# Kernel optimization log

Hardware: AMD Instinct MI355X
Metric: run time of the kernel (lower is better)

The kernel has to match this reference:

```python
"""Hybrid bidirectional encoder trunk with Hymba-style parallel head groups.

Each of the DEPTH layers applies:
  one combined input projection of the (post-normalised) residual stream whose columns are
  partitioned into a bidirectional chunkwise mLSTM head group and a multi-head latent
  attention (MLA) head group -> per-group transforms -> concat -> one output projection
  -> DeepNorm post-LayerNorm -> gated MLP with a centred depthwise conv (ConvFFN)
  -> DeepNorm post-LayerNorm.
16 learned meta tokens are prepended to every sequence and dropped from the outputs.

Inputs : x_prompt (BATCH, SEQ, D_MODEL), x_sample (DEC_BATCH, DEC_SEQ, D_MODEL), weights.
Outputs: (y_prompt (BATCH, SEQ, D_MODEL), y_sample (DEC_BATCH, DEC_SEQ, D_MODEL)).
"""
import jax, jax.numpy as jnp
from jax import lax

D_MODEL = 2048
BATCH = 4
SEQ = 4096
DEPTH = 4
DEC_BATCH = 8
DEC_SEQ = 4096

N_META = 16
ML_HEADS = 4
ML_HEAD_DIM = 256
ML_WIDTH = ML_HEADS * ML_HEAD_DIM
ML_CHUNK = 64
META_PAD = ML_CHUNK - N_META
N_GATES = 4 * ML_HEADS
I_GATE_BIAS = 0.0
F_GATE_BIAS = 3.0
MLA_HEADS = 8
Q_LORA = 512
KV_LORA = 256
QK_NOPE = 128
QK_ROPE = 64
V_HEAD = 128
MLA_WIDTH = MLA_HEADS * V_HEAD
ROPE_THETA = 10000.0
ATTN_BLOCK = 128
MIX_WIDTH = ML_WIDTH + MLA_WIDTH
IN_COLS = 4 * ML_WIDTH + N_GATES + Q_LORA + KV_LORA + QK_ROPE
IN_SPLITS = (ML_WIDTH, 2 * ML_WIDTH, 3 * ML_WIDTH, 4 * ML_WIDTH,
             4 * ML_WIDTH + N_GATES,
             4 * ML_WIDTH + N_GATES + Q_LORA,
             4 * ML_WIDTH + N_GATES + Q_LORA + KV_LORA)
D_FF = 5632
CONV_W = 3
ALPHA = (2 * DEPTH) ** 0.25
BETA = (8 * DEPTH) ** -0.25
EPS = 1e-5
NEG = -1e30


def _layer_norm(x, g, b):
    xf = x.astype(jnp.float32)
    mu = jnp.mean(xf, axis=-1, keepdims=True)
    var = jnp.mean(jnp.square(xf - mu), axis=-1, keepdims=True)
    y = (xf - mu) * lax.rsqrt(var + EPS) * g.astype(jnp.float32) + b.astype(jnp.float32)
    return y.astype(x.dtype)


def _rms_norm(x, g):
    xf = x.astype(jnp.float32)
    y = xf * lax.rsqrt(jnp.mean(jnp.square(xf), axis=-1, keepdims=True) + EPS) * g.astype(jnp.float32)
    return y.astype(x.dtype)


def _rope_tables(seqlen):
    inv_freq = ROPE_THETA ** (-jnp.arange(0, QK_ROPE, 2, dtype=jnp.float32) / QK_ROPE)
    ang = jnp.arange(seqlen, dtype=jnp.float32)[:, None] * inv_freq[None, :]
    return jnp.cos(ang), jnp.sin(ang)


def _rope(x, cos, sin):
    half = QK_ROPE // 2
    xf = x.astype(jnp.float32)
    x1, x2 = xf[..., :half], xf[..., half:]
    return jnp.concatenate([x1 * cos - x2 * sin, x1 * sin + x2 * cos], axis=-1).astype(x.dtype)


def _mlstm_scan(q, k, v, log_i, log_f):
    bsz, nh, plen, dh = q.shape
    n_chunks = plen // ML_CHUNK

    def to_chunks(a):
        a = a.reshape(a.shape[:2] + (n_chunks, ML_CHUNK) + a.shape[3:])
        return jnp.moveaxis(a, 2, 0)

    lower = jnp.tril(jnp.ones((ML_CHUNK, ML_CHUNK), dtype=bool))

    def step(carry, inp):
        c_state, n_state, m_state = carry
        qc, kc, vc, lic, lfc = inp
        b = jnp.cumsum(lfc, axis=-1)
        d_mat = b[..., :, None] - b[..., None, :] + lic[..., None, :]
        d_mat = jnp.where(lower, d_mat, -jnp.inf)
        m_inter = b + m_state[..., None]
        m_t = jnp.maximum(m_inter, jnp.max(d_mat, axis=-1))
        w_inter = jnp.exp(m_inter - m_t)
        s = jnp.einsum('bhtd,bhsd->bhts', qc, kc) * jnp.exp(d_mat - m_t[..., None])
        num = (w_inter[..., None] * jnp.einsum('bhtd,bhde->bhte', qc, c_state)
               + jnp.einsum('bhts,bhse->bhte', s, vc))
        den = w_inter * jnp.einsum('bhtd,bhd->bht', qc, n_state) + jnp.sum(s, axis=-1)
        h = num / jnp.maximum(jnp.abs(den), jnp.exp(-m_t))[..., None]
        b_last = b[..., -1]
        g = b_last[..., None] - b + lic
        m_new = jnp.maximum(b_last + m_state, jnp.max(g, axis=-1))
        a = jnp.exp(b_last + m_state - m_new)
        w = jnp.exp(g - m_new[..., None])
        c_new = a[..., None, None] * c_state + jnp.einsum('bhs,bhsd,bhse->bhde', w, kc, vc)
        n_new = a[..., None] * n_state + jnp.einsum('bhs,bhsd->bhd', w, kc)
        return (c_new, n_new, m_new), h

    init = (jnp.zeros((bsz, nh, dh, dh), jnp.float32),
            jnp.zeros((bsz, nh, dh), jnp.float32),
            jnp.zeros((bsz, nh), jnp.float32))
    _, h = lax.scan(step, init, (to_chunks(q), to_chunks(k), to_chunks(v),
                                 to_chunks(log_i), to_chunks(log_f)))
    return jnp.moveaxis(h, 0, 2).reshape(bsz, nh, plen, dh)


def _mlstm_group(u_q, u_k, u_v, u_o, u_gate, b_gate, norm_g):
    bsz, seqlen, _ = u_q.shape
    f32 = jnp.float32

    def heads(a):
        return a.astype(f32).reshape(bsz, seqlen, ML_HEADS, ML_HEAD_DIM).transpose(0, 2, 1, 3)

    def pad(a, value=0.0):
        widths = ((0, 0), (0, 0), (META_PAD, 0)) + ((0, 0),) * (a.ndim - 3)
        return jnp.pad(a, widths, constant_values=value)

    def flip(a):
        return jnp.flip(a, axis=2)

    q = pad(heads(u_q))
    k = pad(heads(u_k) * ML_HEAD_DIM ** -0.5)
    v = pad(heads(u_v))
    gates = (u_gate.astype(f32) + b_gate.astype(f32)).transpose(0, 2, 1)
    i_fw, f_fw, i_bw, f_bw = jnp.split(gates, 4, axis=1)
    h_fw = _mlstm_scan(q, k, v, pad(i_fw, NEG), pad(jax.nn.log_sigmoid(f_fw)))
    h_bw = flip(_mlstm_scan(flip(q), flip(k), flip(v),
                            flip(pad(i_bw, NEG)), flip(pad(jax.nn.log_sigmoid(f_bw)))))
    h = (h_fw + h_bw)[:, :, META_PAD:]
    mu = jnp.mean(h, axis=-1, keepdims=True)
    var = jnp.mean(jnp.square(h - mu), axis=-1, keepdims=True)
    h = (h - mu) * lax.rsqrt(var + EPS) * norm_g.astype(f32).reshape(ML_HEADS, 1, ML_HEAD_DIM)
    h = h.transpose(0, 2, 1, 3).reshape(bsz, seqlen, ML_WIDTH)
    return (jax.nn.sigmoid(u_o.astype(f32)) * h).astype(u_o.dtype)


def _mla_group(u_dq, u_dkv, u_kr, q_norm_g, kv_norm_g, w_uq, w_ukv, cos, sin):
    bsz, seqlen, _ = u_dq.shape
    q = (_rms_norm(u_dq, q_norm_g) @ w_uq).reshape(bsz, seqlen, MLA_HEADS, QK_NOPE + QK_ROPE)
    q_nope = q[..., :QK_NOPE]
    q_rope = _rope(q[..., QK_NOPE:], cos[:, None, :], sin[:, None, :])
    kv = (_rms_norm(u_dkv, kv_norm_g) @ w_ukv).reshape(bsz, seqlen, MLA_HEADS, QK_NOPE + V_HEAD)
    k_nope, v = kv[..., :QK_NOPE], kv[..., QK_NOPE:]
    k_rope = _rope(u_kr, cos, sin)
    scale = (QK_NOPE + QK_ROPE) ** -0.5

    def attend(blk):
        qn, qr = blk
        s = (jnp.einsum('bthd,bshd->bhts', qn, k_nope)
             + jnp.einsum('bthd,bsd->bhts', qr, k_rope))
        p = jax.nn.softmax(s.astype(jnp.float32) * scale, axis=-1).astype(v.dtype)
        return jnp.einsum('bhts,bshd->bthd', p, v)

    o_meta = attend((q_nope[:, :N_META], q_rope[:, :N_META]))
    n_real = seqlen - N_META
    n_blocks = n_real // ATTN_BLOCK

    def to_blocks(a):
        a = a[:, N_META:].reshape((bsz, n_blocks, ATTN_BLOCK) + a.shape[2:])
        return jnp.moveaxis(a, 1, 0)

    o_real = lax.map(attend, (to_blocks(q_nope), to_blocks(q_rope)))
    o_real = jnp.moveaxis(o_real, 0, 1).reshape(bsz, n_real, MLA_HEADS, V_HEAD)
    return jnp.concatenate([o_meta, o_real], axis=1).reshape(bsz, seqlen, MLA_WIDTH)


def _dwconv(g, w, b):
    seqlen = g.shape[1]
    half = CONV_W // 2
    gp = jnp.pad(g, ((0, 0), (half, half), (0, 0)))
    out = gp[:, 0:seqlen] * w[0]
    for j in range(1, CONV_W):
        out = out + gp[:, j:j + seqlen] * w[j]
    return out + b


def _layer(h, cos, sin, w_in, b_gate, ml_norm_g, q_norm_g, kv_norm_g, w_uq, w_ukv, w_out,
           ln1_g, ln1_b, w_up, conv_w, conv_b, w_down, ln2_g, ln2_b):
    u = h @ w_in
    u_q, u_k, u_v, u_o, u_gate, u_dq, u_dkv, u_kr = jnp.split(u, IN_SPLITS, axis=-1)
    mix = jnp.concatenate([
        _mlstm_group(u_q, u_k, u_v, u_o, u_gate, b_gate, ml_norm_g),
        _mla_group(u_dq, u_dkv, u_kr, q_norm_g, kv_norm_g, w_uq, w_ukv, cos, sin),
    ], axis=-1) @ w_out
    h = _layer_norm(ALPHA * h + mix, ln1_g, ln1_b)
    gate, val = jnp.split(h @ w_up, 2, axis=-1)
    ffn = (jax.nn.silu(_dwconv(gate, conv_w, conv_b)) * val) @ w_down
    return _layer_norm(ALPHA * h + ffn, ln2_g, ln2_b)


def _trunk(x, meta_tokens, params):
    bsz = x.shape[0]
    meta = jnp.broadcast_to(meta_tokens.astype(x.dtype)[None], (bsz, N_META, D_MODEL))
    h = jnp.concatenate([meta, x], axis=1)
    cos, sin = _rope_tables(h.shape[1])
    for l in range(DEPTH):
        h = _layer(h, cos, sin, *[p[l] for p in params])
    return h[:, N_META:]


def setup_inputs(seed: int = 0) -> dict:
    key = jax.random.key(seed)
    ks = jax.random.split(key, 24)

    def nrm(k, shape, scale):
        return jax.random.normal(k, shape, jnp.float32) * scale

    gate_offset = jnp.repeat(jnp.array([I_GATE_BIAS, F_GATE_BIAS, I_GATE_BIAS, F_GATE_BIAS],
                                       jnp.float32), ML_HEADS)
    return {
        'x_prompt': nrm(ks[0], (BATCH, SEQ, D_MODEL), 1.0),
        'x_sample': nrm(ks[1], (DEC_BATCH, DEC_SEQ, D_MODEL), 1.0),
        'meta_tokens': nrm(ks[2], (N_META, D_MODEL), 1.0),
        'w_in': nrm(ks[3], (DEPTH, D_MODEL, IN_COLS), D_MODEL ** -0.5),
        'b_gates': gate_offset + nrm(ks[4], (DEPTH, N_GATES), 0.1),
        'ml_norm_g': 1.0 + nrm(ks[5], (DEPTH, ML_WIDTH), 0.02),
        'q_norm_g': 1.0 + nrm(ks[6], (DEPTH, Q_LORA), 0.02),
        'kv_norm_g': 1.0 + nrm(ks[7], (DEPTH, KV_LORA), 0.02),
        'w_uq': nrm(ks[8], (DEPTH, Q_LORA, MLA_HEADS * (QK_NOPE + QK_ROPE)), Q_LORA ** -0.5),
        'w_ukv': nrm(ks[9], (DEPTH, KV_LORA, MLA_HEADS * (QK_NOPE + V_HEAD)), KV_LORA ** -0.5),
        'w_out': nrm(ks[10], (DEPTH, MIX_WIDTH, D_MODEL), MIX_WIDTH ** -0.5 * BETA),
        'ln1_g': 1.0 + nrm(ks[11], (DEPTH, D_MODEL), 0.02),
        'ln1_b': nrm(ks[12], (DEPTH, D_MODEL), 0.02),
        'w_up': nrm(ks[13], (DEPTH, D_MODEL, 2 * D_FF), D_MODEL ** -0.5),
        'conv_w': nrm(ks[14], (DEPTH, CONV_W, D_FF), CONV_W ** -0.5),
        'conv_b': nrm(ks[15], (DEPTH, D_FF), 0.02),
        'w_down': nrm(ks[16], (DEPTH, D_FF, D_MODEL), D_FF ** -0.5 * BETA),
        'ln2_g': 1.0 + nrm(ks[17], (DEPTH, D_MODEL), 0.02),
        'ln2_b': nrm(ks[18], (DEPTH, D_MODEL), 0.02),
    }


def reference(x_prompt, x_sample, meta_tokens, w_in, b_gates, ml_norm_g, q_norm_g, kv_norm_g,
              w_uq, w_ukv, w_out, ln1_g, ln1_b, w_up, conv_w, conv_b, w_down, ln2_g, ln2_b):
    params = (w_in, b_gates, ml_norm_g, q_norm_g, kv_norm_g, w_uq, w_ukv, w_out,
              ln1_g, ln1_b, w_up, conv_w, conv_b, w_down, ln2_g, ln2_b)
    y_prompt = _trunk(x_prompt, meta_tokens, params)
    y_sample = _trunk(x_sample, meta_tokens, params)
    return (y_prompt, y_sample)
```

## Files before the change

kernel.hip:

```cpp
#include <hip/hip_runtime.h>
#include <cstdio>
#include <cstdint>

#define LAS __attribute__((address_space(3)))
#define GAS __attribute__((address_space(1)))
typedef float f32x2 __attribute__((ext_vector_type(2)));
typedef float f32x8 __attribute__((ext_vector_type(8)));
typedef float f32x16 __attribute__((ext_vector_type(16)));
typedef unsigned u32x2 __attribute__((ext_vector_type(2)));
typedef short s16x4 __attribute__((ext_vector_type(4)));
typedef __bf16 bf16x2v __attribute__((ext_vector_type(2)));

constexpr int DM = 2048, NSEQ = 12, LREAL = 4096, NMETA = 16, DEPTH = 4;
constexpr int NMAIN = NSEQ * LREAL;
constexpr int MROW0 = NMAIN;
constexpr int NTOK = NMAIN + NSEQ * NMETA;
constexpr int NPAN = 193, TP = NPAN * 256;
constexpr int PMETA = 192;
constexpr int INC = 4944, NIN = 5120;
constexpr int DFF = 5632, NUP = 2 * DFF;
constexpr int MLW = 1024, NQ = 1536, NKV = 2048;
constexpr float ALPHA = 1.681792830507429f;
constexpr float EPS = 1e-5f;
constexpr float NEGBIG = -1e30f;

constexpr size_t MiB = 1u << 20;
constexpr size_t WS_CTL = 0, CTL_BYTES = 1 * MiB;
constexpr size_t WS_COS = 1 * MiB;
constexpr size_t WS_SIN = WS_COS + (size_t)4112 * 32 * 4;
constexpr size_t WS_PAR = 2 * MiB + 128 * 1024;
constexpr int PO_BG = 0, PO_MLG = PO_BG + DEPTH * 16, PO_QG = PO_MLG + DEPTH * 1024, PO_KVG = PO_QG + DEPTH * 512, PO_L1G = PO_KVG + DEPTH * 256, PO_L1B = PO_L1G + DEPTH * 2048,
              PO_CW = PO_L1B + DEPTH * 2048, PO_CB = PO_CW + DEPTH * 3 * 5632, PO_L2G = PO_CB + DEPTH * 5632, PO_L2B = PO_L2G + DEPTH * 2048, PO_ONE = PO_L2B + DEPTH * 2048, PO_ZERO = PO_ONE + 2048, PO_END = PO_ZERO + 2048;
static_assert(WS_PAR + (size_t)PO_END * 4 <= 3 * MiB && WS_PAR >= 1 * MiB + 2 * 4112 * 32 * 4, "PAR block placement");
constexpr size_t WS_WIN = 3 * MiB;
constexpr size_t WS_WUQ = WS_WIN + (size_t)NIN * DM * 2;
constexpr size_t WS_WUKV = WS_WUQ + (size_t)NQ * 512 * 2;
constexpr size_t WS_WOUT = WS_WUKV + (size_t)NKV * 256 * 2;
constexpr size_t WS_WUP = WS_WOUT + (size_t)DM * DM * 2;
constexpr size_t WS_WDN = WS_WUP + (size_t)NUP * DM * 2;
constexpr size_t WS_STAT1 = WS_WDN + (size_t)DM * DFF * 2;
constexpr size_t WS_STAT2 = WS_CTL + 512 * 1024;
constexpr size_t WS_H = 100 * MiB;
constexpr size_t WS_PART = WS_H + 208 * MiB;
static_assert((size_t)NMAIN * DM * 2 <= 208 * MiB && 208 * MiB + (size_t)11 * 256 * DM * 4 <= (size_t)NMAIN * DM * 4, "PART sits between the bf16 rows and the f32 meta rows of H");
constexpr size_t WS_HB = WS_H + (size_t)TP * DM * 4;
constexpr size_t WS_R = WS_HB + (size_t)TP * DM * 2;
constexpr size_t WS_UQKVO = WS_R;
constexpr size_t WS_UDQ = WS_UQKVO + (size_t)TP * 4096 * 2;
constexpr size_t WS_UDKV = WS_UDQ + (size_t)TP * 512 * 2;
constexpr size_t WS_GATES = WS_UDKV + (size_t)TP * 256 * 2;
constexpr size_t WS_MKV = WS_GATES + (size_t)TP * 16 * 4;
constexpr size_t WS_KR = WS_MKV + (size_t)TP * NKV * 2;
constexpr size_t WS_RSTD = WS_KR + (size_t)TP * 64 * 2;
constexpr size_t WS_END_A = WS_RSTD + (size_t)TP * 2 * 4;
constexpr size_t WS_ACT = WS_R;
constexpr size_t WS_END_B = WS_ACT + (size_t)TP * DFF * 2;
constexpr size_t WS_NEED = (WS_END_A > WS_END_B ? WS_END_A : WS_END_B);
static_assert(WS_STAT1 + (size_t)TP * 8 <= WS_H && WS_STAT2 + (size_t)TP * 8 <= WS_CTL + CTL_BYTES, "weights and row statistics fit below H");
constexpr size_t DO_HSUM = 0;
constexpr size_t DO_MQ = DO_HSUM + (size_t)TP * MLW * 4;
constexpr size_t DO_GP = 340 * MiB;
constexpr size_t DO_SIDE = 0;
constexpr size_t DO_GVM = 32 * MiB;
static_assert(DO_MQ + (size_t)TP * NQ * 2 <= DO_GP && DO_GP + (size_t)96 * 65 * 200 * 4 <= (size_t)NMAIN * DM * 4 && (size_t)192 * 6 * DFF * 4 <= DO_GVM && DO_GVM + (size_t)256 * NUP * 2 <= (size_t)NMAIN * DM * 4, "d_out scratch fits");
constexpr int CW_BAR = 4096;

constexpr int RING_BYTES = 131072;
constexpr int MISC_OFF = RING_BYTES;
constexpr int LDS_BYTES = 147456;
constexpr int GRID = 256;

__device__ __forceinline__ int pos_of_row(int row) { return row < NMAIN ? NMETA + (row & (LREAL - 1)) : ((row - NMAIN) & (NMETA - 1)); }
__device__ __forceinline__ unsigned pk2(float lo, float hi) { f32x2 v = {lo, hi}; return __builtin_bit_cast(unsigned, __builtin_convertvector(v, bf16x2v)); }
__device__ __forceinline__ float bf_lo(unsigned w) { return __uint_as_float(w << 16); }
__device__ __forceinline__ float bf_hi(unsigned w) { return __uint_as_float(w & 0xffff0000u); }
typedef _Float16 f16x2v __attribute__((ext_vector_type(2)));
__device__ __forceinline__ unsigned pk2h(float lo, float hi) { f32x2 v = {lo, hi}; return __builtin_bit_cast(unsigned, __builtin_convertvector(v, f16x2v)); }
__device__ __forceinline__ float hf_lo(unsigned w) { return (float)__builtin_bit_cast(f16x2v, w)[0]; }
__device__ __forceinline__ float hf_hi(unsigned w) { return (float)__builtin_bit_cast(f16x2v, w)[1]; }
__device__ __forceinline__ float wave_sum(float v) {
#pragma unroll
    for (int o = 1; o < 64; o <<= 1) v += __shfl_xor(v, o);
    return v;
}
__device__ __forceinline__ float wave_max(float v) {
#pragma unroll
    for (int o = 1; o < 64; o <<= 1) v = fmaxf(v, __shfl_xor(v, o));
    return v;
}
namespace pg8 {
#define PG8_LAS __attribute__((address_space(3)))
typedef unsigned short bf16_t;
typedef short bf16x8 __attribute__((ext_vector_type(8)));
typedef float f32x4 __attribute__((ext_vector_type(4)));
typedef unsigned u32x4 __attribute__((ext_vector_type(4)));
constexpr int BM = 256, BK = 64, HALF = 128, HTB = HALF * BK * 2  , STAGE_BYTES = 8 * HTB, NXCD = 8, WGM = 4;

// ... 412 lines not shown

typedef unsigned short bf16_t;
typedef short bf16x8 __attribute__((ext_vector_type(8)));
typedef float f32x4 __attribute__((ext_vector_type(4)));
typedef unsigned u32x4 __attribute__((ext_vector_type(4)));
#define LDS_WAIT() asm volatile("s_waitcnt lgkmcnt(0)" ::: "memory")

struct Params {
    const float* in[19];
};
struct Frame {
    LAS unsigned char* lds;
    int tid, lane, wave, G, bx, vcu, gw, ngw;
};
__device__ __forceinline__ const float* uptr(const LAS unsigned long long* t, int k) {
    const unsigned long long v = t[k]; const unsigned lo = __builtin_amdgcn_readfirstlane((unsigned)v), hi = __builtin_amdgcn_readfirstlane((unsigned)(v >> 32));
    return (const float*)(const GAS float*)(((unsigned long long)hi << 32) | lo); }

template <class CMap>
__device__ __forceinline__ void transpose_load(float (&v)[32], const float* W, int Nsrc, const float* ks, int kb, int nb, int lane, CMap cmap) {
    const int k0 = 64 * kb, n0 = 32 * nb; const int sc = cmap(n0 + (lane & 31));
#pragma unroll
    for (int i = 0; i < 32; ++i) { const int kk = 2 * i + (lane >> 5); float x = 0.f; if (sc >= 0) x = W[(size_t)(k0 + kk) * Nsrc + sc]; if (ks) x *= ks[k0 + kk]; v[i] = x; }
}
__device__ __forceinline__ void transpose_store(const float (&v)[32], int K, bf16_t* WT, LAS float* scr, int kb, int nb, int lane) {
    const int k0 = 64 * kb, n0 = 32 * nb;
#pragma unroll
    for (int i = 0; i < 32; ++i) scr[(2 * i + (lane >> 5)) * 33 + (lane & 31)] = v[i];
    LDS_WAIT(); asm volatile("" ::: "memory");
    const int c = lane & 7;
#pragma unroll
    for (int j = 0; j < 4; ++j) { const int n = (lane >> 3) + 8 * j; const LAS float* s = scr + (8 * c) * 33 + n;
        u32x4 o; o.x = pk2(s[0 * 33], s[1 * 33]); o.y = pk2(s[2 * 33], s[3 * 33]); o.z = pk2(s[4 * 33], s[5 * 33]); o.w = pk2(s[6 * 33], s[7 * 33]);
        *(u32x4*)(WT + (size_t)(n0 + n) * K + k0 + 8 * c) = o; }
    LDS_WAIT(); asm volatile("" ::: "memory");
}
template <class CMap>
__device__ __forceinline__ void transpose_matrix(const Frame& F, const float* W, int K, int Nsrc, int Ndst, bf16_t* WT, const float* ks, LAS float* scr, CMap cmap) {
    const int nnb = Ndst / 32, items = (K / 64) * nnb;
    for (int it = F.gw; it < items; it += 2 * F.ngw) { const int it2 = it + F.ngw; float va[32], vb[32];
        transpose_load(va, W, Nsrc, ks, it / nnb, it % nnb, F.lane, cmap);
        if (it2 < items) transpose_load(vb, W, Nsrc, ks, it2 / nnb, it2 % nnb, F.lane, cmap);
        transpose_store(va, K, WT, scr, it / nnb, it % nnb, F.lane);
        if (it2 < items) transpose_store(vb, K, WT, scr, it2 / nnb, it2 % nnb, F.lane); }
}
__device__ __forceinline__ int rope_perm(int m) { const int g = m >> 3, j = m & 7; return j < 4 ? 4 * g + j : 32 + 4 * g + (j - 4); }
struct CMapIn { __device__ int operator()(int n) const {
    if (n < 4096) return n; if (n < 4608) return 4112 + (n - 4096); if (n < 4864) return 4624 + (n - 4608);
    if (n < 4928) return 4880 + rope_perm(n - 4864); if (n < 4944) return 4096 + (n - 4928); return -1; } };
struct CMapQ { __device__ int operator()(int n) const { const int h = n / 192, o = n % 192; return o < 128 ? n : h * 192 + 128 + rope_perm(o - 128); } };
struct CMapUp { __device__ int operator()(int n) const { const int pn = n >> 8, j = n & 255; return j < 128 ? 128 * pn + j : DFF + 128 * pn + (j - 128); } };
struct CMapId { __device__ int operator()(int n) const { return n; } };

__device__ __forceinline__ void convert_weights(const Frame& F, unsigned char* ws, const LAS unsigned long long* pt, int l) {
    LAS float* scr = (LAS float*)(F.lds + F.wave * 8448);
    const float* w_in = uptr(pt, 3) + (size_t)l * DM * INC; const float* w_uq = uptr(pt, 8) + (size_t)l * 512 * NQ; const float* w_ukv = uptr(pt, 9) + (size_t)l * 256 * NKV;
    const float* w_out = uptr(pt, 10) + (size_t)l * DM * DM; const float* w_up = uptr(pt, 13) + (size_t)l * DM * NUP; const float* w_dn = uptr(pt, 16) + (size_t)l * DFF * DM;
    const float* qg = uptr(pt, 6) + (size_t)l * 512; const float* kvg = uptr(pt, 7) + (size_t)l * 256;
    transpose_matrix(F, w_in, DM, INC, NIN, (bf16_t*)(ws + WS_WIN), nullptr, scr, CMapIn());
    transpose_matrix(F, w_uq, 512, NQ, NQ, (bf16_t*)(ws + WS_WUQ), qg, scr, CMapQ());
    transpose_matrix(F, w_ukv, 256, NKV, NKV, (bf16_t*)(ws + WS_WUKV), kvg, scr, CMapId());
    transpose_matrix(F, w_out, DM, DM, DM, (bf16_t*)(ws + WS_WOUT), nullptr, scr, CMapId());
    transpose_matrix(F, w_up, DM, NUP, NUP, (bf16_t*)(ws + WS_WUP), nullptr, scr, CMapUp());
    transpose_matrix(F, w_dn, DFF, DM, DM, (bf16_t*)(ws + WS_WDN), nullptr, scr, CMapId());
}

__device__ __forceinline__ void prologue(const Frame& F, unsigned char* ws, const LAS unsigned long long* pt) {
    float* COS = (float*)(ws + WS_COS); float* SIN = (float*)(ws + WS_SIN);
    for (int i = F.bx * 512 + F.tid; i < 4112 * 32; i += F.G * 512) { const int pos = i >> 5, f = i & 31;
        const float inv = powf(10000.0f, -(float)(2 * f) / 64.0f); const float ang = (float)pos * inv; float s, c; sincosf(ang, &s, &c); COS[i] = c; SIN[i] = s; }
    { float* PAR = (float*)(ws + WS_PAR); const int gt = F.bx * 512 + F.tid, nt = F.G * 512;
      for (int i = gt; i < DEPTH * 16; i += nt) PAR[PO_BG + i] = uptr(pt, 4)[i];
      for (int i = gt; i < DEPTH * 1024; i += nt) PAR[PO_MLG + i] = uptr(pt, 5)[i];
      for (int i = gt; i < DEPTH * 512; i += nt) PAR[PO_QG + i] = uptr(pt, 6)[i];
      for (int i = gt; i < DEPTH * 256; i += nt) PAR[PO_KVG + i] = uptr(pt, 7)[i];
      for (int i = gt; i < 2048; i += nt) { PAR[PO_ONE + i] = 1.f; PAR[PO_ZERO + i] = 0.f; }
      { float* ST2 = (float*)(ws + WS_STAT2); for (int i = gt; i < TP; i += nt) { ST2[2 * i] = 0.f; ST2[2 * i + 1] = 1.f; } }
      for (int i = gt; i < DEPTH * 2048; i += nt) { PAR[PO_L1G + i] = uptr(pt, 11)[i]; PAR[PO_L1B + i] = uptr(pt, 12)[i]; PAR[PO_L2G + i] = uptr(pt, 17)[i]; PAR[PO_L2B + i] = uptr(pt, 18)[i]; }
      for (int i = gt; i < DEPTH * 3 * 5632; i += nt) PAR[PO_CW + i] = uptr(pt, 14)[i];
      for (int i = gt; i < DEPTH * 5632; i += nt) PAR[PO_CB + i] = uptr(pt, 15)[i]; }
    float* H = (float*)(ws + WS_H); bf16_t* HB = (bf16_t*)(ws + WS_HB);
    const float* xp = uptr(pt, 0); const float* xs = uptr(pt, 1); const float* mt = uptr(pt, 2);
    for (int row0 = F.gw; row0 < TP; row0 += 2 * F.ngw) {
        f32x4 v[2][8];
#pragma unroll
        for (int r = 0; r < 2; ++r) { const int row = row0 + r * F.ngw; const float* src = nullptr;
            if (row < 4 * LREAL) src = xp + (size_t)row * DM; else if (row < NMAIN) src = xs + (size_t)(row - 4 * LREAL) * DM; else if (row < NTOK) src = mt + (size_t)((row - NMAIN) & 15) * DM;
#pragma unroll
            for (int j = 0; j < 8; ++j) { v[r][j] = (f32x4){0.f, 0.f, 0.f, 0.f}; if (src) v[r][j] = ((const f32x4*)src)[F.lane + 64 * j]; } }
#pragma unroll
        for (int r = 0; r < 2; ++r) { const int row = row0 + r * F.ngw; if (row < TP) {
            f32x4* hd = (f32x4*)(H + (size_t)row * DM) + F.lane; u32x2* bd = (u32x2*)(HB + (size_t)row * DM) + F.lane; u32x2* hb = (u32x2*)((bf16_t*)H + (size_t)row * DM) + F.lane;
#pragma unroll
            for (int j = 0; j < 8; ++j) { const f32x4 x = v[r][j];
                u32x2 w; w.x = pk2(x[0], x[1]); w.y = pk2(x[2], x[3]); bd[64 * j] = w;
                if (row >= NMAIN) hd[64 * j] = x * ALPHA;
                else { u32x2 wh; wh.x = pk2h(x[0], x[1]); wh.y = pk2h(x[2], x[3]); hb[64 * j] = wh; } } } }
    }
}

__device__ __forceinline__ void ln_one(const f32x4 (&vin)[8], int row, int lane, float* __restrict__ Hw, bf16_t* __restrict__ HB, const float* __restrict__ g, const float* __restrict__ b, float* __restrict__ ST) {
    f32x4 v[8]; float s = 0.f;
#pragma unroll
    for (int j = 0; j < 8; ++j) { v[j] = vin[j]; s += (v[j][0] + v[j][1]) + (v[j][2] + v[j][3]); }
    const float mean = wave_sum(s) * (1.f / DM); float q = 0.f;
#pragma unroll
    for (int j = 0; j < 8; ++j) { v[j] = v[j] - mean; q += (v[j][0] * v[j][0] + v[j][1] * v[j][1]) + (v[j][2] * v[j][2] + v[j][3] * v[j][3]); }
    const float rstd = rsqrtf(wave_sum(q) * (1.f / DM) + EPS);
    if (lane == 0) { f32x2 ms = {mean, rstd}; *(f32x2*)(ST + (size_t)row * 2) = ms; }
    u32x2* bd = (u32x2*)(HB + (size_t)row * DM) + lane; f32x4* hp = (f32x4*)(Hw + (size_t)row * DM) + lane;
#pragma unroll
    for (int j = 0; j < 8; ++j) { const f32x4 gg = ((const f32x4*)g)[lane + 64 * j], bb = ((const f32x4*)b)[lane + 64 * j]; const f32x4 y = v[j] * rstd * gg + bb;
        u32x2 w; w.x = pk2(y[0], y[1]); w.y = pk2(y[2], y[3]); bd[64 * j] = w;
        hp[64 * j] = y * ALPHA; }
}
__device__ __forceinline__ void ln_one_bf(const u32x4 (&vin)[4], int row, int lane, bf16_t* __restrict__ HB, const float* __restrict__ g, const float* __restrict__ b, float* __restrict__ ST, float* __restrict__ out) {
    f32x4 v[8]; float s = 0.f;
#pragma unroll
    for (int j = 0; j < 4; ++j) { v[2 * j] = (f32x4){hf_lo(vin[j].x), hf_hi(vin[j].x), hf_lo(vin[j].y), hf_hi(vin[j].y)}; v[2 * j + 1] = (f32x4){hf_lo(vin[j].z), hf_hi(vin[j].z), hf_lo(vin[j].w), hf_hi(vin[j].w)}; }
// ... 459 lines not shown
#ifndef PHM
#define PHM 0xffff
#endif
#ifndef REP_ML
#define REP_ML 1
#endif
#ifndef REP_ATTN
#define REP_ATTN 1
#endif
#ifndef REP_CONV
#define REP_CONV 1
#endif
#ifndef REP_SMALL
#define REP_SMALL 1
#endif
#ifndef KV_SPLIT
#define KV_SPLIT 193
#endif
#ifndef REP_WIN
#define REP_WIN 1
#endif
#ifndef REP_UP
#define REP_UP 1
#endif
__global__ void __launch_bounds__(512, 2) fwd_kernel(Params P, unsigned char* ws_arg, unsigned char* out_arg) {
    extern __shared__ __attribute__((aligned(16))) unsigned char lds_raw[];
    Frame F;
    F.lds = (LAS unsigned char*)lds_raw;
    F.tid = threadIdx.x; F.lane = F.tid & 63; F.wave = __builtin_amdgcn_readfirstlane(F.tid >> 6);
    F.G = GRID; F.bx = blockIdx.x; F.vcu = (F.bx % 8) * (GRID / 8) + F.bx / 8;
    F.gw = F.vcu * 8 + F.wave; F.ngw = F.G * 8;
    { unsigned char* ws0 = ws_arg;
      for (int u = F.tid; u < (LDS_BYTES - MISC_OFF) / 4; u += 512) ((LAS unsigned*)(F.lds + MISC_OFF))[u] = 0u;
      __syncthreads();
      (void)ws0; }
    LAS unsigned long long* ptab = (LAS unsigned long long*)(F.lds + MISC_OFF + 64);
    if (F.tid == 0) {
#pragma unroll
        for (int k = 0; k < 19; ++k) ptab[k] = (unsigned long long)(uintptr_t)P.in[k]; }
    __syncthreads();
    XcdBarrier bar = xcd_barrier_post((unsigned*)(ws_arg + WS_CTL) + CW_BAR, (volatile LAS unsigned*)(F.lds + MISC_OFF));
    LAS float* sc = (LAS float*)(F.lds + MISC_OFF + 1024);
#define BXL() ({ int b__ = F.bx; asm volatile("" : "+s"(b__)); b__; })
#define PFRAME() Frame Fp = F; { int t_ = threadIdx.x; asm volatile("" : "+v"(t_)); Fp.tid = t_; Fp.lane = t_ & 63; int b_ = BXL(); Fp.bx = b_; Fp.vcu = (b_ % 8) * (GRID / 8) + b_ / 8; Fp.gw = Fp.vcu * 8 + Fp.wave; }
#define WSB() ({ GAS unsigned char* w__ = (GAS unsigned char*)ws_arg; asm volatile("" : "+s"(w__)); (unsigned char*)w__; })
#ifndef STAG_N
#define STAG_N 1
#endif
#ifdef STAG_ON
#define STAGGER() do { int s__ = (BXL() * 37) & 255; for (int i__ = 0; i__ < s__; ++i__) __builtin_amdgcn_s_sleep(STAG_N); } while (0)
#else
#define STAGGER() do {} while (0)
#endif
#define DOB() ({ GAS unsigned char* w__ = (GAS unsigned char*)out_arg; asm volatile("" : "+s"(w__)); (unsigned char*)w__; })

    { unsigned char* ws = WSB(); prologue(F, ws, ptab); convert_weights(F, ws, ptab, 0); }
    xcd_barrier(bar);

    for (int l = 0; l < DEPTH; ++l) {
        { unsigned char* ws = WSB();
          pg8::Gemm g{(bf16_t*)(ws + WS_HB), (bf16_t*)(ws + WS_WIN), TP, NIN, DM, DM}; pg8::PanelOrder S; S.init(NPAN, 0, 0, 0, NIN, F.G, BXL());
          pg8::EpiWin E{(bf16_t*)(ws + WS_UQKVO), (bf16_t*)(ws + WS_UDQ), (bf16_t*)(ws + WS_UDKV), (bf16_t*)(ws + WS_KR), (float*)(ws + WS_GATES), (const float*)(ws + WS_COS), (const float*)(ws + WS_SIN)};
#if PHM & 2
          STAGGER(); pg8::gemm_phase<pg8::EpiWin, pg8::PanelOrder, true, true>(F.lds, g, S, E);
#endif
        }
#if REP_WIN > 1
        __syncthreads();
        { unsigned char* ws = WSB();
          pg8::Gemm g{(bf16_t*)(ws + WS_HB), (bf16_t*)(ws + WS_WIN), TP, NIN, DM, DM}; pg8::PanelOrder S; S.init(NPAN, 0, 0, 0, NIN, F.G, BXL());
          pg8::EpiWin E{(bf16_t*)(ws + WS_UQKVO), (bf16_t*)(ws + WS_UDQ), (bf16_t*)(ws + WS_UDKV), (bf16_t*)(ws + WS_KR), (float*)(ws + WS_GATES), (const float*)(ws + WS_COS), (const float*)(ws + WS_SIN)};
          pg8::gemm_phase<pg8::EpiWin, pg8::PanelOrder, true, true>(F.lds, g, S, E);
        }
#endif
        xcd_barrier(bar);
        { unsigned char* ws = WSB(); unsigned char* dob = DOB(); PFRAME(); rstd_rows(Fp, (bf16_t*)(ws + WS_UDQ), (bf16_t*)(ws + WS_UDKV), (float*)(ws + WS_RSTD));
          ml::gate_prep(Fp.gw, Fp.ngw, Fp.lane, (const float*)(ws + WS_GATES), (const float*)(ws + WS_PAR) + PO_BG + l * 16, (float*)(dob + DO_GP)); }
#if REP_SMALL > 1
        { unsigned char* ws = WSB(); unsigned char* dob = DOB(); PFRAME(); rstd_rows(Fp, (bf16_t*)(ws + WS_UDQ), (bf16_t*)(ws + WS_UDKV), (float*)(ws + WS_RSTD));
          ml::gate_prep(Fp.gw, Fp.ngw, Fp.lane, (const float*)(ws + WS_GATES), (const float*)(ws + WS_PAR) + PO_BG + l * 16, (float*)(dob + DO_GP)); }
#endif
        xcd_barrier(bar);
        if (F.bx >= 192) {
        { unsigned char* ws = WSB(); unsigned char* dob = DOB();
          pg8::Gemm g{(bf16_t*)(ws + WS_UDQ), (bf16_t*)(ws + WS_WUQ), TP, NQ, 512, 512}; pg8::PanelOrder S; S.init(NPAN, 0, 0, 0, NQ, GRID - 192, BXL() - 192);
          pg8::EpiQ E{(bf16_t*)(dob + DO_MQ), (const float*)(ws + WS_RSTD), (const float*)(ws + WS_COS), (const float*)(ws + WS_SIN)};
#if PHM & 4
          pg8::gemm_phase<pg8::EpiQ, pg8::PanelOrder, true, true>(F.lds, g, S, E);
#endif
        }
        { unsigned char* ws = WSB();
          pg8::Gemm g{(bf16_t*)(ws + WS_UDKV), (bf16_t*)(ws + WS_WUKV), TP, NKV, 256, 256}; pg8::PanelOrder S; S.init(NPAN, 0, 0, 0, NKV, GRID - 192, BXL() - 192);
          pg8::EpiBf16G E{(bf16_t*)(ws + WS_MKV), NKV, (const float*)(ws + WS_RSTD) + 1, 0, -1, 0};
#if PHM & 8
          pg8::gemm_phase<pg8::EpiBf16G, pg8::PanelOrder, true, true>(F.lds, g, S, E);
#endif
        }
        } else {
#ifndef NO_ML
        for (int rep_ = 0; rep_ < REP_ML; ++rep_)
        { unsigned char* ws = WSB(); unsigned char* dob = DOB();
          ml::mlstm_phase(BXL(), (const bf16_t*)(ws + WS_UQKVO), (const float*)(dob + DO_GP), (float*)(dob + DO_HSUM), F.lds, sc); }
#endif
        }
        xcd_barrier(bar);
        { unsigned char* ws = WSB(); unsigned char* dob = DOB(); PFRAME();
          if (Fp.vcu >= 96) mlstm_finalize(Fp, (Fp.vcu - 96) * 8 + Fp.wave, (GRID - 96) * 8, (const float*)(dob + DO_HSUM), (const bf16_t*)(ws + WS_UQKVO), (const float*)(ws + WS_PAR) + PO_MLG + l * MLW, (bf16_t*)(ws + WS_HB)); }
#ifndef NO_ATTN
        for (int rep_ = 0; rep_ < REP_ATTN; ++rep_)
        { unsigned char* ws = WSB(); unsigned char* dob = DOB();
          att::attn_phase(({ int b__ = BXL(); (b__ % 8) * (GRID / 8) + b__ / 8; }), (const bf16_t*)(dob + DO_MQ), (const bf16_t*)(ws + WS_MKV), (const bf16_t*)(ws + WS_KR), (bf16_t*)(ws + WS_HB), (LAS char*)F.lds); }
#endif
        xcd_barrier(bar);
        { unsigned char* ws = WSB();
          pg8::Gemm g{(bf16_t*)(ws + WS_HB), (bf16_t*)(ws + WS_WOUT), TP, DM, DM, DM}; pg8::PanelOrder S; S.init(192, 0, 0, 0, DM, F.G, BXL());
          pg8::EpiResidLn E{(bf16_t*)(ws + WS_H), DM, ALPHA, (const float*)(ws + WS_STAT2), (const float*)(ws + WS_PAR) + (l > 0 ? PO_L2G + (l - 1) * DM : PO_ONE), (const float*)(ws + WS_PAR) + (l > 0 ? PO_L2B + (l - 1) * DM : PO_ZERO)};
#if PHM & 16
          STAGGER(); pg8::gemm_phase<pg8::EpiResidLn, pg8::PanelOrder, true, true>(F.lds, g, S, E);
#endif
        }
        { unsigned char* ws = WSB();
          pg8::Gemm g{(bf16_t*)(ws + WS_HB), (bf16_t*)(ws + WS_WOUT), TP, DM, DM / 4, DM}; pg8::SplitOrder S; S.init(PMETA, DM, 4, F.G, BXL());
          pg8::EpiPart E{(float*)(ws + WS_PART), DM};
#if PHM & 16
          pg8::gemm_phase<pg8::EpiPart, pg8::SplitOrder, true, true>(F.lds, g, S, E);
#endif
        }
        xcd_barrier(bar);
        { unsigned char* ws = WSB(); PFRAME(); ln_rows(Fp, (float*)(ws + WS_H), (bf16_t*)(ws + WS_HB), (const float*)(ws + WS_PAR) + PO_L1G + l * DM, (const float*)(ws + WS_PAR) + PO_L1B + l * DM, (float*)(ws + WS_STAT1), nullptr, (const float*)(ws + WS_PART), 4); }
        xcd_barrier(bar);
        { unsigned char* ws = WSB(); unsigned char* dob = DOB();
          pg8::Gemm g{(bf16_t*)(ws + WS_HB), (bf16_t*)(ws + WS_WUP), TP, NUP, DM, DM}; pg8::PanelOrder S; S.init(NPAN, 0, 0, 0, NUP, F.G, BXL());
          pg8::EpiFfn E{(bf16_t*)(ws + WS_ACT), (float*)(dob + DO_SIDE), (bf16_t*)(dob + DO_GVM), (const float*)(ws + WS_PAR) + PO_CW + (size_t)l * 3 * DFF, (const float*)(ws + WS_PAR) + PO_CB + (size_t)l * DFF, (LAS float*)(F.lds + MISC_OFF + 8192)};
#if PHM & 32
          STAGGER(); pg8::gemm_phase<pg8::EpiFfn, pg8::PanelOrder, true, true>(F.lds, g, S, E);
#if REP_UP > 1
          __syncthreads(); pg8::gemm_phase<pg8::EpiFfn, pg8::PanelOrder, true, true>(F.lds, g, S, E);
#endif
#endif
        }
        xcd_barrier(bar);
        { unsigned char* ws = WSB(); unsigned char* dob = DOB(); PFRAME();
          ffn_fixup(Fp, (const float*)(dob + DO_SIDE), (const bf16_t*)(dob + DO_GVM), (bf16_t*)(ws + WS_ACT), (const float*)(ws + WS_PAR) + PO_CW + (size_t)l * 3 * DFF, (const float*)(ws + WS_PAR) + PO_CB + (size_t)l * DFF); }
#if REP_SMALL > 1
        { unsigned char* ws = WSB(); unsigned char* dob = DOB(); PFRAME();
          ffn_fixup(Fp, (const float*)(dob + DO_SIDE), (const bf16_t*)(dob + DO_GVM), (bf16_t*)(ws + WS_ACT), (const float*)(ws + WS_PAR) + PO_CW + (size_t)l * 3 * DFF, (const float*)(ws + WS_PAR) + PO_CB + (size_t)l * DFF); }
#endif
        xcd_barrier(bar);
        { unsigned char* ws = WSB();
          pg8::Gemm g{(bf16_t*)(ws + WS_ACT), (bf16_t*)(ws + WS_WDN), TP, DM, DFF, DFF}; pg8::PanelOrder S; S.init(192, 0, 0, 0, DM, F.G, BXL());
          pg8::EpiResidLn E{(bf16_t*)(ws + WS_H), DM, ALPHA, (const float*)(ws + WS_STAT1), (const float*)(ws + WS_PAR) + PO_L1G + l * DM, (const float*)(ws + WS_PAR) + PO_L1B + l * DM};
#if PHM & 64
          STAGGER(); pg8::gemm_phase<pg8::EpiResidLn, pg8::PanelOrder, true, true>(F.lds, g, S, E);
#endif
        }
        { unsigned char* ws = WSB();
          pg8::Gemm g{(bf16_t*)(ws + WS_ACT), (bf16_t*)(ws + WS_WDN), TP, DM, DFF / 11, DFF}; pg8::SplitOrder S; S.init(PMETA, DM, 11, F.G, BXL());
          pg8::EpiPart E{(float*)(ws + WS_PART), DM};
#if PHM & 64
          pg8::gemm_phase<pg8::EpiPart, pg8::SplitOrder, true, true>(F.lds, g, S, E);
#endif
        }
        xcd_barrier(bar);
        { unsigned char* ws = WSB(); unsigned char* dob = DOB();
          PFRAME(); ln_rows(Fp, (float*)(ws + WS_H), (bf16_t*)(ws + WS_HB), (const float*)(ws + WS_PAR) + PO_L2G + l * DM, (const float*)(ws + WS_PAR) + PO_L2B + l * DM, (float*)(ws + WS_STAT2), l == DEPTH - 1 ? (float*)dob : nullptr, (const float*)(ws + WS_PART), 11); }
        if (l + 1 < DEPTH) { unsigned char* ws = WSB(); PFRAME(); convert_weights(Fp, ws, ptab, l + 1); }
#if REP_CONV > 1
        if (l + 1 < DEPTH) { __syncthreads(); unsigned char* ws = WSB(); PFRAME(); convert_weights(Fp, ws, ptab, l + 1); }
#endif
        xcd_barrier(bar);
    }
}

extern "C" void kernel_launch(void* const* d_in, const int* in_sizes, int n_in, void* d_out, int out_size, void* d_ws, size_t ws_size, hipStream_t stream) {
    static int grid = 0;
    if (grid == 0) {
        if (n_in != 19 || out_size != NMAIN * DM || ws_size < WS_NEED) { fprintf(stderr, "kernel_launch: unexpected shapes (n_in %d out %d ws %zu need %zu)\n", n_in, out_size, ws_size, (size_t)WS_NEED); grid = -1; return; }
        int dev = 0, cus = 0;
        if (hipGetDevice(&dev) != hipSuccess || hipDeviceGetAttribute(&cus, hipDeviceAttributeMultiprocessorCount, dev) != hipSuccess) { grid = -1; return; }
        if (hipFuncSetAttribute((const void*)fwd_kernel, hipFuncAttributeMaxDynamicSharedMemorySize, LDS_BYTES) != hipSuccess) { fprintf(stderr, "kernel_launch: hipFuncSetAttribute failed\n"); grid = -1; return; }
        int per_cu = 0;
        if (hipOccupancyMaxActiveBlocksPerMultiprocessor(&per_cu, (const void*)fwd_kernel, 512, LDS_BYTES) != hipSuccess || per_cu < 1) { fprintf(stderr, "kernel_launch: occupancy query says %d blocks per CU\n", per_cu); (void)hipGetLastError(); grid = -1; return; }
        if (cus < GRID) { fprintf(stderr, "kernel_launch: needs %d CUs, device has %d\n", GRID, cus); grid = -1; return; }
        grid = GRID;
    }
    if (grid < 0) return;
    (void)hipMemsetAsync((char*)d_ws + WS_CTL, 0, CTL_BYTES, stream);
    Params p{};
    for (int i = 0; i < 19; ++i) p.in[i] = (const float*)d_in[i];
    hipLaunchKernelGGL(fwd_kernel, dim3(grid), dim3(512), LDS_BYTES, stream, p, (unsigned char*)d_ws, (unsigned char*)d_out);
}
```

Measured before the change: 25.74 ms.

## Double-buffer converted weights and overlap next-layer conversion with GEMM phases

Adds a second bf16 weight set in workspace, alternating by layer parity, so the next layer's weights can be transposed and converted while the current layer still reads its own. Conversion of most matrices now runs after the input-projection GEMM on blocks with index 20 and up. The up-projection weight conversion runs after the up GEMM on blocks 44 and up. This removes the serialized conversion step at the end of each layer. In exchange the converting blocks do extra work inside compute phases, which may unbalance those phases, and the second weight set reuses workspace memory between the split-K partials and the H meta rows.

```diff
diff --git a/kernel.hip b/kernel.hip
--- a/kernel.hip
+++ b/kernel.hip
@@ -43,6 +43,9 @@
 constexpr size_t WS_H = 100 * MiB;
 constexpr size_t WS_PART = WS_H + 208 * MiB;
 static_assert((size_t)NMAIN * DM * 2 <= 208 * MiB && 208 * MiB + (size_t)11 * 256 * DM * 4 <= (size_t)NMAIN * DM * 4, "PART sits between the bf16 rows and the f32 meta rows of H");
+constexpr size_t WS_WSET2 = WS_H + 240 * MiB;
+constexpr size_t WSET_BYTES = WS_STAT1 - WS_WIN, WSET_DELTA = WS_WSET2 - WS_WIN;
+static_assert(WS_PART + (size_t)11 * 256 * DM * 4 <= WS_WSET2 && WS_WSET2 + WSET_BYTES <= WS_H + (size_t)NMAIN * DM * 4, "second weight set sits between the split-K parts and the f32 meta rows of H");
 constexpr size_t WS_HB = WS_H + (size_t)TP * DM * 4;
 constexpr size_t WS_R = WS_HB + (size_t)TP * DM * 2;
 constexpr size_t WS_UQKVO = WS_R;
@@ -561,19 +564,22 @@
 struct CMapUp { __device__ int operator()(int n) const { const int pn = n >> 8, j = n & 255; return j < 128 ? 128 * pn + j : DFF + 128 * pn + (j - 128); } };
 struct CMapId { __device__ int operator()(int n) const { return n; } };
 
-__device__ __forceinline__ void convert_weights(const Frame& F, unsigned char* ws, const LAS unsigned long long* pt, int l) {
+__device__ __forceinline__ void convert_weights(const Frame& F, unsigned char* ws_, const LAS unsigned long long* pt, int l, size_t wo, int slot) {
+    unsigned char* ws = ws_ + wo;
     LAS float* scr = (LAS float*)(F.lds + F.wave * 8448);
-    const float* w_in = uptr(pt, 3) + (size_t)l * DM * INC; const float* w_uq = uptr(pt, 8) + (size_t)l * 512 * NQ; const float* w_ukv = uptr(pt, 9) + (size_t)l * 256 * NKV;
-    const float* w_out = uptr(pt, 10) + (size_t)l * DM * DM; const float* w_up = uptr(pt, 13) + (size_t)l * DM * NUP; const float* w_dn = uptr(pt, 16) + (size_t)l * DFF * DM;
-    const float* qg = uptr(pt, 6) + (size_t)l * 512; const float* kvg = uptr(pt, 7) + (size_t)l * 256;
-    transpose_matrix(F, w_in, DM, INC, NIN, (bf16_t*)(ws + WS_WIN), nullptr, scr, CMapIn());
-    transpose_matrix(F, w_uq, 512, NQ, NQ, (bf16_t*)(ws + WS_WUQ), qg, scr, CMapQ());
-    transpose_matrix(F, w_ukv, 256, NKV, NKV, (bf16_t*)(ws + WS_WUKV), kvg, scr, CMapId());
-    transpose_matrix(F, w_out, DM, DM, DM, (bf16_t*)(ws + WS_WOUT), nullptr, scr, CMapId());
-    transpose_matrix(F, w_up, DM, NUP, NUP, (bf16_t*)(ws + WS_WUP), nullptr, scr, CMapUp());
-    transpose_matrix(F, w_dn, DFF, DM, DM, (bf16_t*)(ws + WS_WDN), nullptr, scr, CMapId());
-}
-
+    if (slot != 1) {
+        const float* w_in = uptr(pt, 3) + (size_t)l * DM * INC; const float* w_uq = uptr(pt, 8) + (size_t)l * 512 * NQ; const float* w_ukv = uptr(pt, 9) + (size_t)l * 256 * NKV;
+        const float* w_out = uptr(pt, 10) + (size_t)l * DM * DM; const float* w_dn = uptr(pt, 16) + (size_t)l * DFF * DM;
+        const float* qg = uptr(pt, 6) + (size_t)l * 512; const float* kvg = uptr(pt, 7) + (size_t)l * 256;
+        transpose_matrix(F, w_in, DM, INC, NIN, (bf16_t*)(ws + WS_WIN), nullptr, scr, CMapIn());
+        transpose_matrix(F, w_uq, 512, NQ, NQ, (bf16_t*)(ws + WS_WUQ), qg, scr, CMapQ());
+        transpose_matrix(F, w_ukv, 256, NKV, NKV, (bf16_t*)(ws + WS_WUKV), kvg, scr, CMapId());
+        transpose_matrix(F, w_out, DM, DM, DM, (bf16_t*)(ws + WS_WOUT), nullptr, scr, CMapId());
+        transpose_matrix(F, w_dn, DFF, DM, DM, (bf16_t*)(ws + WS_WDN), nullptr, scr, CMapId());
+    }
+    if (slot != 0) { const float* w_up = uptr(pt, 13) + (size_t)l * DM * NUP;
+        transpose_matrix(F, w_up, DM, NUP, NUP, (bf16_t*)(ws + WS_WUP), nullptr, scr, CMapUp()); }
+}
 __device__ __forceinline__ void prologue(const Frame& F, unsigned char* ws, const LAS unsigned long long* pt) {
     float* COS = (float*)(ws + WS_COS); float* SIN = (float*)(ws + WS_SIN);
     for (int i = F.bx * 512 + F.tid; i < 4112 * 32; i += F.G * 512) { const int pos = i >> 5, f = i & 31;
@@ -1139,23 +1145,25 @@
 #else
 #define STAGGER() do {} while (0)
 #endif
+#define WOFS(l_) (((l_) & 1) ? WSET_DELTA : (size_t)0)
 #define DOB() ({ GAS unsigned char* w__ = (GAS unsigned char*)out_arg; asm volatile("" : "+s"(w__)); (unsigned char*)w__; })
 
-    { unsigned char* ws = WSB(); prologue(F, ws, ptab); convert_weights(F, ws, ptab, 0); }
+    { unsigned char* ws = WSB(); prologue(F, ws, ptab); convert_weights(F, ws, ptab, 0, 0, -1); }
     xcd_barrier(bar);
 
     for (int l = 0; l < DEPTH; ++l) {
         { unsigned char* ws = WSB();
-          pg8::Gemm g{(bf16_t*)(ws + WS_HB), (bf16_t*)(ws + WS_WIN), TP, NIN, DM, DM}; pg8::PanelOrder S; S.init(NPAN, 0, 0, 0, NIN, F.G, BXL());
+          pg8::Gemm g{(bf16_t*)(ws + WS_HB), (bf16_t*)(ws + WOFS(l) + WS_WIN), TP, NIN, DM, DM}; pg8::PanelOrder S; S.init(NPAN, 0, 0, 0, NIN, F.G, BXL());
           pg8::EpiWin E{(bf16_t*)(ws + WS_UQKVO), (bf16_t*)(ws + WS_UDQ), (bf16_t*)(ws + WS_UDKV), (bf16_t*)(ws + WS_KR), (float*)(ws + WS_GATES), (const float*)(ws + WS_COS), (const float*)(ws + WS_SIN)};
 #if PHM & 2
           STAGGER(); pg8::gemm_phase<pg8::EpiWin, pg8::PanelOrder, true, true>(F.lds, g, S, E);
 #endif
         }
+        if (l + 1 < DEPTH && BXL() >= 20) { unsigned char* ws = WSB(); PFRAME(); Fp.gw = (Fp.bx - 20) * 8 + Fp.wave; Fp.ngw = (GRID - 20) * 8; convert_weights(Fp, ws, ptab, l + 1, WOFS(l + 1), 0); }
 #if REP_WIN > 1
         __syncthreads();
         { unsigned char* ws = WSB();
-          pg8::Gemm g{(bf16_t*)(ws + WS_HB), (bf16_t*)(ws + WS_WIN), TP, NIN, DM, DM}; pg8::PanelOrder S; S.init(NPAN, 0, 0, 0, NIN, F.G, BXL());
+          pg8::Gemm g{(bf16_t*)(ws + WS_HB), (bf16_t*)(ws + WOFS(l) + WS_WIN), TP, NIN, DM, DM}; pg8::PanelOrder S; S.init(NPAN, 0, 0, 0, NIN, F.G, BXL());
           pg8::EpiWin E{(bf16_t*)(ws + WS_UQKVO), (bf16_t*)(ws + WS_UDQ), (bf16_t*)(ws + WS_UDKV), (bf16_t*)(ws + WS_KR), (float*)(ws + WS_GATES), (const float*)(ws + WS_COS), (const float*)(ws + WS_SIN)};
           pg8::gemm_phase<pg8::EpiWin, pg8::PanelOrder, true, true>(F.lds, g, S, E);
         }
@@ -1170,14 +1178,14 @@
         xcd_barrier(bar);
         if (F.bx >= 192) {
         { unsigned char* ws = WSB(); unsigned char* dob = DOB();
-          pg8::Gemm g{(bf16_t*)(ws + WS_UDQ), (bf16_t*)(ws + WS_WUQ), TP, NQ, 512, 512}; pg8::PanelOrder S; S.init(NPAN, 0, 0, 0, NQ, GRID - 192, BXL() - 192);
+          pg8::Gemm g{(bf16_t*)(ws + WS_UDQ), (bf16_t*)(ws + WOFS(l) + WS_WUQ), TP, NQ, 512, 512}; pg8::PanelOrder S; S.init(NPAN, 0, 0, 0, NQ, GRID - 192, BXL() - 192);
           pg8::EpiQ E{(bf16_t*)(dob + DO_MQ), (const float*)(ws + WS_RSTD), (const float*)(ws + WS_COS), (const float*)(ws + WS_SIN)};
 #if PHM & 4
           pg8::gemm_phase<pg8::EpiQ, pg8::PanelOrder, true, true>(F.lds, g, S, E);
 #endif
         }
         { unsigned char* ws = WSB();
-          pg8::Gemm g{(bf16_t*)(ws + WS_UDKV), (bf16_t*)(ws + WS_WUKV), TP, NKV, 256, 256}; pg8::PanelOrder S; S.init(NPAN, 0, 0, 0, NKV, GRID - 192, BXL() - 192);
+          pg8::Gemm g{(bf16_t*)(ws + WS_UDKV), (bf16_t*)(ws + WOFS(l) + WS_WUKV), TP, NKV, 256, 256}; pg8::PanelOrder S; S.init(NPAN, 0, 0, 0, NKV, GRID - 192, BXL() - 192);
           pg8::EpiBf16G E{(bf16_t*)(ws + WS_MKV), NKV, (const float*)(ws + WS_RSTD) + 1, 0, -1, 0};
 #if PHM & 8
           pg8::gemm_phase<pg8::EpiBf16G, pg8::PanelOrder, true, true>(F.lds, g, S, E);
@@ -1200,14 +1208,14 @@
 #endif
         xcd_barrier(bar);
         { unsigned char* ws = WSB();
-          pg8::Gemm g{(bf16_t*)(ws + WS_HB), (bf16_t*)(ws + WS_WOUT), TP, DM, DM, DM}; pg8::PanelOrder S; S.init(192, 0, 0, 0, DM, F.G, BXL());
+          pg8::Gemm g{(bf16_t*)(ws + WS_HB), (bf16_t*)(ws + WOFS(l) + WS_WOUT), TP, DM, DM, DM}; pg8::PanelOrder S; S.init(192, 0, 0, 0, DM, F.G, BXL());
           pg8::EpiResidLn E{(bf16_t*)(ws + WS_H), DM, ALPHA, (const float*)(ws + WS_STAT2), (const float*)(ws + WS_PAR) + (l > 0 ? PO_L2G + (l - 1) * DM : PO_ONE), (const float*)(ws + WS_PAR) + (l > 0 ? PO_L2B + (l - 1) * DM : PO_ZERO)};
 #if PHM & 16
           STAGGER(); pg8::gemm_phase<pg8::EpiResidLn, pg8::PanelOrder, true, true>(F.lds, g, S, E);
 #endif
         }
         { unsigned char* ws = WSB();
-          pg8::Gemm g{(bf16_t*)(ws + WS_HB), (bf16_t*)(ws + WS_WOUT), TP, DM, DM / 4, DM}; pg8::SplitOrder S; S.init(PMETA, DM, 4, F.G, BXL());
+          pg8::Gemm g{(bf16_t*)(ws + WS_HB), (bf16_t*)(ws + WOFS(l) + WS_WOUT), TP, DM, DM / 4, DM}; pg8::SplitOrder S; S.init(PMETA, DM, 4, F.G, BXL());
           pg8::EpiPart E{(float*)(ws + WS_PART), DM};
 #if PHM & 16
           pg8::gemm_phase<pg8::EpiPart, pg8::SplitOrder, true, true>(F.lds, g, S, E);
@@ -1217,7 +1225,7 @@
         { unsigned char* ws = WSB(); PFRAME(); ln_rows(Fp, (float*)(ws + WS_H), (bf16_t*)(ws + WS_HB), (const float*)(ws + WS_PAR) + PO_L1G + l * DM, (const float*)(ws + WS_PAR) + PO_L1B + l * DM, (float*)(ws + WS_STAT1), nullptr, (const float*)(ws + WS_PART), 4); }
         xcd_barrier(bar);
         { unsigned char* ws = WSB(); unsigned char* dob = DOB();
-          pg8::Gemm g{(bf16_t*)(ws + WS_HB), (bf16_t*)(ws + WS_WUP), TP, NUP, DM, DM}; pg8::PanelOrder S; S.init(NPAN, 0, 0, 0, NUP, F.G, BXL());
+          pg8::Gemm g{(bf16_t*)(ws + WS_HB), (bf16_t*)(ws + WOFS(l) + WS_WUP), TP, NUP, DM, DM}; pg8::PanelOrder S; S.init(NPAN, 0, 0, 0, NUP, F.G, BXL());
           pg8::EpiFfn E{(bf16_t*)(ws + WS_ACT), (float*)(dob + DO_SIDE), (bf16_t*)(dob + DO_GVM), (const float*)(ws + WS_PAR) + PO_CW + (size_t)l * 3 * DFF, (const float*)(ws + WS_PAR) + PO_CB + (size_t)l * DFF, (LAS float*)(F.lds + MISC_OFF + 8192)};
 #if PHM & 32
           STAGGER(); pg8::gemm_phase<pg8::EpiFfn, pg8::PanelOrder, true, true>(F.lds, g, S, E);
@@ -1226,6 +1234,7 @@
 #endif
 #endif
         }
+        if (l + 1 < DEPTH && BXL() >= 44) { unsigned char* ws = WSB(); PFRAME(); Fp.gw = (Fp.bx - 44) * 8 + Fp.wave; Fp.ngw = (GRID - 44) * 8; convert_weights(Fp, ws, ptab, l + 1, WOFS(l + 1), 1); }
         xcd_barrier(bar);
         { unsigned char* ws = WSB(); unsigned char* dob = DOB(); PFRAME();
           ffn_fixup(Fp, (const float*)(dob + DO_SIDE), (const bf16_t*)(dob + DO_GVM), (bf16_t*)(ws + WS_ACT), (const float*)(ws + WS_PAR) + PO_CW + (size_t)l * 3 * DFF, (const float*)(ws + WS_PAR) + PO_CB + (size_t)l * DFF); }
@@ -1235,14 +1244,14 @@
 #endif
         xcd_barrier(bar);
         { unsigned char* ws = WSB();
-          pg8::Gemm g{(bf16_t*)(ws + WS_ACT), (bf16_t*)(ws + WS_WDN), TP, DM, DFF, DFF}; pg8::PanelOrder S; S.init(192, 0, 0, 0, DM, F.G, BXL());
+          pg8::Gemm g{(bf16_t*)(ws + WS_ACT), (bf16_t*)(ws + WOFS(l) + WS_WDN), TP, DM, DFF, DFF}; pg8::PanelOrder S; S.init(192, 0, 0, 0, DM, F.G, BXL());
           pg8::EpiResidLn E{(bf16_t*)(ws + WS_H), DM, ALPHA, (const float*)(ws + WS_STAT1), (const float*)(ws + WS_PAR) + PO_L1G + l * DM, (const float*)(ws + WS_PAR) + PO_L1B + l * DM};
 #if PHM & 64
           STAGGER(); pg8::gemm_phase<pg8::EpiResidLn, pg8::PanelOrder, true, true>(F.lds, g, S, E);
 #endif
         }
         { unsigned char* ws = WSB();
-          pg8::Gemm g{(bf16_t*)(ws + WS_ACT), (bf16_t*)(ws + WS_WDN), TP, DM, DFF / 11, DFF}; pg8::SplitOrder S; S.init(PMETA, DM, 11, F.G, BXL());
+          pg8::Gemm g{(bf16_t*)(ws + WS_ACT), (bf16_t*)(ws + WOFS(l) + WS_WDN), TP, DM, DFF / 11, DFF}; pg8::SplitOrder S; S.init(PMETA, DM, 11, F.G, BXL());
           pg8::EpiPart E{(float*)(ws + WS_PART), DM};
 #if PHM & 64
           pg8::gemm_phase<pg8::EpiPart, pg8::SplitOrder, true, true>(F.lds, g, S, E);
@@ -1251,9 +1260,7 @@
         xcd_barrier(bar);
         { unsigned char* ws = WSB(); unsigned char* dob = DOB();
           PFRAME(); ln_rows(Fp, (float*)(ws + WS_H), (bf16_t*)(ws + WS_HB), (const float*)(ws + WS_PAR) + PO_L2G + l * DM, (const float*)(ws + WS_PAR) + PO_L2B + l * DM, (float*)(ws + WS_STAT2), l == DEPTH - 1 ? (float*)dob : nullptr, (const float*)(ws + WS_PART), 11); }
-        if (l + 1 < DEPTH) { unsigned char* ws = WSB(); PFRAME(); convert_weights(Fp, ws, ptab, l + 1); }
 #if REP_CONV > 1
-        if (l + 1 < DEPTH) { __syncthreads(); unsigned char* ws = WSB(); PFRAME(); convert_weights(Fp, ws, ptab, l + 1); }
 #endif
         xcd_barrier(bar);
     }
```

After: 25.63 ms. No clear change (-0.4%).
